# Kernel optimization log

Hardware: AMD Instinct MI355X
Metric: run time of the kernel (lower is better)

## Reference

```python
"""One layer of a hybrid decoder trunk with parallel head groups (Hymba-style), followed by the final RMSNorm.

Inputs:
  x   (BATCH, SEQ, D_MODEL) float32  residual stream
  mem (BATCH, MEM_LEN, D_MODEL) float32  fixed memory tokens
  plus learned parameters (see setup_inputs).
Output: (BATCH, SEQ, D_MODEL).

Per layer:
  1. x += W_out( concat[ norm(dilated-window attention heads), norm(short gated conv channels) ] ),
     with both head groups cut from ONE combined input projection of rmsnorm(x).
  2. x += 4-head cross-attention from rmsnorm(x) into rmsnorm(mem).
  3. x += squared-ReLU MLP(rmsnorm(x)).
Then a final RMSNorm.
"""
import math
import jax, jax.numpy as jnp
from jax import lax

D_MODEL = 1024
BATCH = 8
SEQ = 4096
DEPTH = 1

MEM_LEN = 256
ATT_WIDTH = D_MODEL // 2
HEAD_DIM = 64
N_ATT_HEADS = ATT_WIDTH // HEAD_DIM
CONV_WIDTH = D_MODEL - ATT_WIDTH
CONV_K = 3
DILATED_PATTERNS = ((128, 1), (512, 4), (2048, 16))
N_MEM_HEADS = 4
MEM_HEAD_DIM = D_MODEL // N_MEM_HEADS
D_FF = 4 * D_MODEL
NORM_EPS = 1e-6
NEG_INF = -1e30
IN_COLS = 3 * ATT_WIDTH + 3 * CONV_WIDTH


def rms_norm(x, g):
    xf = x.astype(jnp.float32)
    y = xf * lax.rsqrt(jnp.mean(xf * xf, axis=-1, keepdims=True) + NORM_EPS)
    return (y * g.astype(jnp.float32)).astype(x.dtype)


def dilated_window_attention(q, k, v, window, dilation):
    """Causal dilated sliding-window attention, NoPE.
    q, k, v: (B, S, H, E). Query t attends to keys t - j*dilation, j = 0..window//dilation.
    Keys are gathered by stride: positions are regrouped by residue mod dilation, giving
    subsequences on which the pattern is a plain causal band of window//dilation steps,
    evaluated as banded blocks (current block + previous block).
    Returns output (B, S, H, E) and log softmax denominator (B, S, H) in float32."""
    b, s, h, e = q.shape
    steps = window // dilation
    span = steps * dilation
    s_pad = -(-s // span) * span
    nb = s_pad // span
    pad = ((0, 0), (0, s_pad - s), (0, 0), (0, 0))

    def blocks(t):
        return jnp.pad(t, pad).reshape(b, nb, steps, dilation, h, e)

    def with_prev(t):
        prev = jnp.pad(t, ((0, 0), (1, 0), (0, 0), (0, 0), (0, 0), (0, 0)))[:, :-1]
        return jnp.concatenate([prev, t], axis=2)

    qb = blocks(q)
    kk = with_prev(blocks(k))
    vv = with_prev(blocks(v))
    scale = 1.0 / math.sqrt(e)
    scores = jnp.einsum('bnqrhe,bnkrhe->bnrhqk', qb, kk).astype(jnp.float32) * scale
    i = jnp.arange(steps)[:, None]
    j = jnp.arange(2 * steps)[None, :]
    band = (j >= i) & (j <= i + steps)
    has_prev = (jnp.arange(nb) > 0)[:, None, None]
    valid = band[None] & (has_prev | (j[None] >= steps))
    scores = jnp.where(valid[None, :, None, None], scores, NEG_INF)
    lse = jax.nn.logsumexp(scores, axis=-1)
    p = jnp.exp(scores - lse[..., None]).astype(v.dtype)
    o = jnp.einsum('bnrhqk,bnkrhe->bnqrhe', p, vv)
    o = o.reshape(b, s_pad, h, e)[:, :s]
    lse = jnp.transpose(lse, (0, 1, 4, 2, 3)).reshape(b, s_pad, h)[:, :s]
    return o, lse


def short_gated_conv(bg, cg, xc, conv_w):
    """y = B * causal_depthwise_conv3(C * x); inputs (B, S, CONV_WIDTH), conv_w (CONV_K, CONV_WIDTH)."""
    u = cg * xc
    up = jnp.pad(u, ((0, 0), (CONV_K - 1, 0), (0, 0)))
    s = u.shape[1]
    conv = sum(up[:, tap:tap + s] * conv_w[tap] for tap in range(CONV_K))
    return bg * conv


def hybrid_mixer(h, w_in, conv_w, g_attn_out, g_conv_out, w_out):
    b, s, _ = h.shape
    proj = h @ w_in
    q, k, v, bg, cg, xc = jnp.split(proj, 6, axis=-1)
    q = q.reshape(b, s, N_ATT_HEADS, HEAD_DIM)
    k = k.reshape(b, s, N_ATT_HEADS, HEAD_DIM)
    v = v.reshape(b, s, N_ATT_HEADS, HEAD_DIM)
    outs, lses = [], []
    for window, dilation in DILATED_PATTERNS:
        o, lse = dilated_window_attention(q, k, v, window, dilation)
        outs.append(o)
        lses.append(lse)
    mix_w = jax.nn.softmax(jnp.stack(lses, axis=0), axis=0)
    attn = jnp.einsum('pbsh,pbshe->bshe', mix_w, jnp.stack(outs, axis=0).astype(jnp.float32))
    attn = attn.astype(h.dtype).reshape(b, s, ATT_WIDTH)
    conv = short_gated_conv(bg, cg, xc, conv_w)
    merged = jnp.concatenate([rms_norm(attn, g_attn_out), rms_norm(conv, g_conv_out)], axis=-1)
    return merged @ w_out


def memory_cross_attention(h, mem_n, w_q_mem, w_kv_mem, w_o_mem):
    b, s, _ = h.shape
    q = (h @ w_q_mem).reshape(b, s, N_MEM_HEADS, MEM_HEAD_DIM)
    kv = mem_n @ w_kv_mem
    k, v = jnp.split(kv, 2, axis=-1)
    k = k.reshape(b, MEM_LEN, N_MEM_HEADS, MEM_HEAD_DIM)
    v = v.reshape(b, MEM_LEN, N_MEM_HEADS, MEM_HEAD_DIM)
    scores = jnp.einsum('bshe,bmhe->bhsm', q, k).astype(jnp.float32) / math.sqrt(MEM_HEAD_DIM)
    p = jax.nn.softmax(scores, axis=-1).astype(v.dtype)
    o = jnp.einsum('bhsm,bmhe->bshe', p, v).reshape(b, s, D_MODEL)
    return o @ w_o_mem


def squared_relu_mlp(h, w_up, w_down):
    a = jax.nn.relu(h @ w_up)
    return (a * a) @ w_down


def setup_inputs(seed: int = 0) -> dict:
    key = jax.random.key(seed)
    ks = jax.random.split(key, 17)
    f32 = jnp.float32

    def dense(k, fan_in, shape, gain=1.0):
        return jax.random.normal(k, shape, f32) * (gain * fan_in ** -0.5)

    def gain(k, n):
        return 1.0 + 0.02 * jax.random.normal(k, (n,), f32)

    return {
        "x": jax.random.normal(ks[0], (BATCH, SEQ, D_MODEL), f32),
        "mem": jax.random.normal(ks[1], (BATCH, MEM_LEN, D_MODEL), f32),
        "g_mix": gain(ks[2], D_MODEL),
        "w_in": dense(ks[3], D_MODEL, (D_MODEL, IN_COLS)),
        "conv_w": dense(ks[4], CONV_K, (CONV_K, CONV_WIDTH)),
        "g_attn_out": gain(ks[5], ATT_WIDTH),
        "g_conv_out": gain(ks[6], CONV_WIDTH),
        "w_out": dense(ks[7], D_MODEL, (D_MODEL, D_MODEL), 0.5),
        "g_xattn": gain(ks[8], D_MODEL),
        "g_mem": gain(ks[9], D_MODEL),
        "w_q_mem": dense(ks[10], D_MODEL, (D_MODEL, D_MODEL)),
        "w_kv_mem": dense(ks[11], D_MODEL, (D_MODEL, 2 * D_MODEL)),
        "w_o_mem": dense(ks[12], D_MODEL, (D_MODEL, D_MODEL), 0.5),
        "g_mlp": gain(ks[13], D_MODEL),
        "w_up": dense(ks[14], D_MODEL, (D_MODEL, D_FF)),
        "w_down": dense(ks[15], D_FF, (D_FF, D_MODEL), 0.5),
        "g_final": gain(ks[16], D_MODEL),
    }


def reference(x, mem, g_mix, w_in, conv_w, g_attn_out, g_conv_out, w_out,
              g_xattn, g_mem, w_q_mem, w_kv_mem, w_o_mem,
              g_mlp, w_up, w_down, g_final):
    for _ in range(DEPTH):
        x = x + hybrid_mixer(rms_norm(x, g_mix), w_in, conv_w, g_attn_out, g_conv_out, w_out)
        x = x + memory_cross_attention(rms_norm(x, g_xattn), rms_norm(mem, g_mem),
                                       w_q_mem, w_kv_mem, w_o_mem)
        x = x + squared_relu_mlp(rms_norm(x, g_mlp), w_up, w_down)
    return rms_norm(x, g_final)
```

## Files before the change

### kernel.hip

```cpp
#include <hip/hip_runtime.h>
#include <hip/hip_cooperative_groups.h>
#include <cstdio>
#include <cstdint>
namespace cg = cooperative_groups;

#ifndef N_LAUNCHES
#define N_LAUNCHES 1
#endif
#ifndef NAIVE_ATTN
#define NAIVE_ATTN 0
#endif

namespace pg8 {
#define PG8_LAS __attribute__((address_space(3)))
typedef unsigned short bf16_t;
typedef short bf16x8 __attribute__((ext_vector_type(8)));
typedef float f32x4 __attribute__((ext_vector_type(4)));
typedef unsigned u32x4 __attribute__((ext_vector_type(4)));
constexpr int BM = 256, BK = 64, HALF = 128, HTB = HALF * BK * 2  , STAGE_BYTES = 8 * HTB, NXCD = 8, WGM = 8;

__host__ __device__ __forceinline__ int lds_byte(int r, int c) { const int st = (r >> 4) * 2 + (c >> 5), rr = r & 15, cc = c & 31, ob = rr * 64 + cc * 2; return st * 1024 + (ob ^ (((ob >> 9) & 1) << 5)); }
__host__ __device__ __forceinline__ void stage_rc(int b, int& R, int& C) { const int st = b / 1024, sb = b % 1024, swz = sb ^ (((sb >> 9) & 1) << 5); R = (st >> 1) * 16 + swz / 64; C = (st & 1) * 32 + (swz % 64) / 2; }
__host__ __device__ __forceinline__ int perm32(int rho) { const int n = rho >> 4, i = rho & 15; return 8 * (i >> 2) + 4 * n + (i & 3); }

struct Unit { int pm, pn; const char* a; const char* b; };
struct Gemm { int K, lda, ldb; };

struct StaticOrder {
    int nM, nN, nwg, G, c;
    __host__ __device__ void init(int M, int N, int G_, int c_) { nM = M / BM; nN = N / BM; nwg = nM * nN; G = G_; c = c_; }
    __host__ __device__ bool next(int i, Unit& u) const {
        const long L = (long)i * G + c; if (L >= nwg) return false;
        int wgid = (int)L; { const int q = nwg / NXCD, r = nwg % NXCD, xcd = wgid % NXCD, off = wgid / NXCD; wgid = (xcd < r ? xcd * (q + 1) : r * (q + 1) + (xcd - r) * q) + off; }
        const int nig = WGM * nN, gid = wgid / nig, fm = gid * WGM, gsz = (nM - fm) < WGM ? (nM - fm) : WGM;
        u.pm = fm + ((wgid % nig) % gsz); u.pn = (wgid % nig) / gsz; return true;
    }
};
__device__ __forceinline__ unsigned cvt_pk_bf16(float lo, float hi) { unsigned r; asm volatile("v_cvt_pk_bf16_f32 %0, %1, %2" : "=v"(r) : "v"(lo), "v"(hi)); return r; }

__device__ __forceinline__ u32x4 pack8(f32x4 v0, f32x4 v1) { u32x4 w; w.x = cvt_pk_bf16(v0[0], v0[1]); w.y = cvt_pk_bf16(v0[2], v0[3]); w.z = cvt_pk_bf16(v1[0], v1[1]); w.w = cvt_pk_bf16(v1[2], v1[3]); return w; }
__device__ __forceinline__ float sum16(const float* sp) { const f32x4 a = *(const f32x4*)sp, b = *(const f32x4*)(sp + 4), c = *(const f32x4*)(sp + 8), d = *(const f32x4*)(sp + 12);
    return ((a[0] + a[1]) + (a[2] + a[3])) + ((b[0] + b[1]) + (b[2] + b[3])) + ((c[0] + c[1]) + (c[2] + c[3])) + ((d[0] + d[1]) + (d[2] + d[3])); }

struct EpiStore {
    static constexpr bool PERM = true, AFTER_DRAIN = false;
    bf16_t* O; int ldc; int npn_scaled; float scale0;
    __device__ __forceinline__ void operator()(f32x4 (&acc)[2][2][4][2], const Unit& u, int wr, int wc, int fr, int fq) const {
        const int row0 = u.pm * BM + wr * 64 + fr, col0 = u.pn * BM + wc * 32 + 8 * fq;
        const float sc = (u.pn < npn_scaled) ? scale0 : 1.0f;
#pragma unroll
        for (int ai = 0; ai < 2; ++ai)
#pragma unroll
            for (int m = 0; m < 4; ++m) { bf16_t* rowp = O + (size_t)(row0 + ai * HALF + m * 16) * ldc + col0;
#pragma unroll
                for (int bj = 0; bj < 2; ++bj) *(u32x4*)(rowp + bj * HALF) = pack8(acc[ai][bj][m][0] * sc, acc[ai][bj][m][1] * sc); }
    }
};
template <bool BASE_BF16> struct EpiResid {
    static constexpr bool PERM = true, AFTER_DRAIN = false;
    const void* base; float* out; bf16_t* xb; float* SS;
    __device__ __forceinline__ void operator()(f32x4 (&acc)[2][2][4][2], const Unit& u, int wr, int wc, int fr, int fq) const {
        const int row0 = u.pm * BM + wr * 64 + fr, col0 = u.pn * BM + wc * 32 + 8 * fq;
#pragma unroll
        for (int ai = 0; ai < 2; ++ai)
#pragma unroll
            for (int m = 0; m < 4; ++m) { const int row = row0 + ai * HALF + m * 16; float ss = 0.f;
#pragma unroll
                for (int bj = 0; bj < 2; ++bj) { const size_t off = (size_t)row * 1024 + col0 + bj * HALF;
                    f32x4 b0, b1;
                    if (BASE_BF16) { const u32x4 w = *(const u32x4*)((const bf16_t*)base + off);
                        b0 = (f32x4){__uint_as_float(w.x << 16), __uint_as_float(w.x & 0xffff0000u), __uint_as_float(w.y << 16), __uint_as_float(w.y & 0xffff0000u)};
                        b1 = (f32x4){__uint_as_float(w.z << 16), __uint_as_float(w.z & 0xffff0000u), __uint_as_float(w.w << 16), __uint_as_float(w.w & 0xffff0000u)}; }
                    else { b0 = *(const f32x4*)((const float*)base + off); b1 = *(const f32x4*)((const float*)base + off + 4); }
                    const f32x4 v0 = acc[ai][bj][m][0] + b0, v1 = acc[ai][bj][m][1] + b1;
                    if (out) { *(f32x4*)(out + off) = v0; *(f32x4*)(out + off + 4) = v1; }
                    if (xb) *(u32x4*)(xb + off) = pack8(v0, v1);
                    ss += ((v0[0] * v0[0] + v0[1] * v0[1]) + (v0[2] * v0[2] + v0[3] * v0[3])) + ((v1[0] * v1[0] + v1[1] * v1[1]) + (v1[2] * v1[2] + v1[3] * v1[3])); }
                if (SS) { ss += __shfl_xor(ss, 16); ss += __shfl_xor(ss, 32); if (fq == 0) SS[(size_t)row * 16 + u.pn * 4 + wc] = ss; }
                asm volatile("" ::: "memory"); }
    }
};
struct EpiRelu2 {
    static constexpr bool PERM = true, AFTER_DRAIN = false;
    const float* SS; bf16_t* O;
    __device__ __forceinline__ void operator()(f32x4 (&acc)[2][2][4][2], const Unit& u, int wr, int wc, int fr, int fq) const {
        const int row0 = u.pm * BM + wr * 64 + fr, col0 = u.pn * BM + wc * 32 + 8 * fq;
#pragma unroll
        for (int ai = 0; ai < 2; ++ai)
#pragma unroll
            for (int m = 0; m < 4; ++m) { const int row = row0 + ai * HALF + m * 16;
                const float rs = 1.0f / sqrtf(sum16(SS + (size_t)row * 16) * (1.0f / 1024.0f) + 1e-6f);
                bf16_t* rowp = O + (size_t)row * 4096 + col0;
#pragma unroll
                for (int bj = 0; bj < 2; ++bj) { f32x4 v0 = acc[ai][bj][m][0] * rs, v1 = acc[ai][bj][m][1] * rs;
#pragma unroll
                    for (int e = 0; e < 4; ++e) { const float a = fmaxf(v0[e], 0.f), b = fmaxf(v1[e], 0.f); v0[e] = a * a; v1[e] = b * b; }
                    *(u32x4*)(rowp + bj * HALF) = pack8(v0, v1); } }
    }
};
struct EpiSoftmax {
    static constexpr bool PERM = true, AFTER_DRAIN = false;
    const float* SS; bf16_t* P; PG8_LAS float* xch;
    __device__ __forceinline__ void operator()(f32x4 (&acc)[2][2][4][2], const Unit& u, int wr, int wc, int fr, int fq) const {
        const int row0 = u.pm * BM + wr * 64 + fr, col0 = u.pn * BM + wc * 32 + 8 * fq;
        float mw[2][4];
#pragma unroll
        for (int ai = 0; ai < 2; ++ai)
#pragma unroll
            for (int m = 0; m < 4; ++m) { const int row = row0 + ai * HALF + m * 16; const int rl = ai * HALF + wr * 64 + m * 16 + fr;
                const float sc = (1.0f / sqrtf(sum16(SS + (size_t)row * 16) * (1.0f / 1024.0f) + 1e-6f)) * (0.0625f * 1.4426950408889634f);
                float mx = -3.0e38f;
#pragma unroll
                for (int bj = 0; bj < 2; ++bj)
#pragma unroll
                    for (int n = 0; n < 2; ++n) { f32x4 v = acc[ai][bj][m][n] * sc; acc[ai][bj][m][n] = v; mx = fmaxf(mx, fmaxf(fmaxf(v[0], v[1]), fmaxf(v[2], v[3]))); }
                mx = fmaxf(mx, __shfl_xor(mx, 16)); mx = fmaxf(mx, __shfl_xor(mx, 32));
                float l = 0.f;
#pragma unroll
                for (int bj = 0; bj < 2; ++bj)
#pragma unroll
                    for (int n = 0; n < 2; ++n) { f32x4 v = acc[ai][bj][m][n];
#pragma unroll
                        for (int e = 0; e < 4; ++e) { v[e] = exp2f(v[e] - mx); l += v[e]; }
                        acc[ai][bj][m][n] = v; }
                l += __shfl_xor(l, 16); l += __shfl_xor(l, 32);
                mw[ai][m] = mx;
                if (fq == 0) { xch[rl * 8 + wc * 2] = mx; xch[rl * 8 + wc * 2 + 1] = l; } }
        asm volatile("s_waitcnt lgkmcnt(0)\n\ts_barrier" ::: "memory");
#pragma unroll
        for (int ai = 0; ai < 2; ++ai)
#pragma unroll
            for (int m = 0; m < 4; ++m) { const int row = row0 + ai * HALF + m * 16; const int rl = ai * HALF + wr * 64 + m * 16 + fr;
                const f32x4 x0 = *(const PG8_LAS f32x4*)(xch + rl * 8), x1 = *(const PG8_LAS f32x4*)(xch + rl * 8 + 4);
                const float M = fmaxf(fmaxf(x0[0], x0[2]), fmaxf(x1[0], x1[2]));
                const float L = (x0[1] * exp2f(x0[0] - M) + x0[3] * exp2f(x0[2] - M)) + (x1[1] * exp2f(x1[0] - M) + x1[3] * exp2f(x1[2] - M));
                const float fac = exp2f(mw[ai][m] - M) / L;
                bf16_t* rowp = P + (size_t)row * 1024 + col0;
#pragma unroll
                for (int bj = 0; bj < 2; ++bj) *(u32x4*)(rowp + bj * HALF) = pack8(acc[ai][bj][m][0] * fac, acc[ai][bj][m][1] * fac); }
        asm volatile("s_waitcnt lgkmcnt(0)" ::: "memory");
    }
};

// ... 193 lines not shown
constexpr int NB = 8, SEQ = 4096, DM = 1024, MTOK = NB * SEQ, MEMLEN = 256, MMEM = NB * MEMLEN, INC = 3072, FF = 4096, AW = 512;
constexpr float EPS = 1e-6f, LOG2E = 1.4426950408889634f;
constexpr int NWAVES = 8;
constexpr size_t MiB = 1u << 20;
constexpr size_t WS_WIN = 1 * MiB, WS_WOUT = 7 * MiB, WS_WQS = 9 * MiB, WS_WKV = 11 * MiB, WS_WO = 15 * MiB, WS_WUP = 17 * MiB, WS_WDN = 25 * MiB;
constexpr size_t WS_MEMN = 33 * MiB, WS_KV = 37 * MiB, WS_MT = 45 * MiB, WS_NT = 61 * MiB, WS_SS1 = 77 * MiB, WS_SS2 = 79 * MiB;
constexpr size_t WS_H1 = 96 * MiB;
constexpr size_t WS_PROJ = 160 * MiB;
constexpr size_t WS_MRG = 352 * MiB;
constexpr size_t WS_HID = 96 * MiB;
constexpr size_t WS_LSE = 82 * MiB;
constexpr size_t WS_OP01 = 96 * MiB;
constexpr size_t WS_OP2 = 416 * MiB;
constexpr size_t WS_END = 448 * MiB;
constexpr int RING_BYTES = 131072, XCH_OFF = RING_BYTES, LDS_BYTES = RING_BYTES + 8192 + 4096;

#define LAS __attribute__((address_space(3)))
typedef unsigned short bf16;
typedef float f32x4 __attribute__((ext_vector_type(4)));
typedef unsigned u32x4 __attribute__((ext_vector_type(4)));
typedef unsigned u32x2 __attribute__((ext_vector_type(2)));
#define LDS_WAIT() asm volatile("s_waitcnt lgkmcnt(0)" ::: "memory")
__device__ __forceinline__ unsigned f2bf(float f) { unsigned u = __builtin_bit_cast(unsigned, f); return (u + 0x7fffu + ((u >> 16) & 1u)) >> 16; }
__device__ __forceinline__ unsigned pk2(float lo, float hi) { return f2bf(lo) | (f2bf(hi) << 16); }
__device__ __forceinline__ float bf2f(unsigned v) { return __uint_as_float(v << 16); }
__device__ __forceinline__ float wave_sum(float v) {
#pragma unroll
    for (int o = 1; o < 64; o <<= 1) v += __shfl_xor(v, o);
    return v;
}

__device__ __forceinline__ void p0_transpose_item(const float* W, int K, int N, bf16* WT, const float* gain, LAS float* scr, int item, int lane) {
    const int nblk = N / 32, kb = item / nblk, nb = item % nblk, k0 = 64 * kb, n0 = 32 * nb;
#pragma unroll 8
    for (int i = 0; i < 32; ++i) { const int kk = 2 * i + (lane >> 5); const float g = gain ? gain[k0 + kk] : 1.0f; scr[kk * 33 + (lane & 31)] = W[(size_t)(k0 + kk) * N + n0 + (lane & 31)] * g; }
    LDS_WAIT(); asm volatile("" ::: "memory");
    const int c = lane & 7;
#pragma unroll
    for (int j = 0; j < 4; ++j) { const int n = (lane >> 3) + 8 * j; const LAS float* s = scr + (8 * c) * 33 + n;
        u32x4 o; o.x = pk2(s[0 * 33], s[1 * 33]); o.y = pk2(s[2 * 33], s[3 * 33]); o.z = pk2(s[4 * 33], s[5 * 33]); o.w = pk2(s[6 * 33], s[7 * 33]);
        *(u32x4*)(WT + (size_t)(n0 + n) * K + k0 + 8 * c) = o; }
    LDS_WAIT(); asm volatile("" ::: "memory");
}
__device__ __forceinline__ void rms_row_to_bf16(const float* xrow, const float* g, bf16* orow, int lane) {
    const f32x4* xr = (const f32x4*)xrow + lane; const f32x4* gr = (const f32x4*)g + lane;
    f32x4 v[4]; float s = 0.f;
#pragma unroll
    for (int j = 0; j < 4; ++j) { v[j] = xr[64 * j]; s += (v[j][0] * v[j][0] + v[j][1] * v[j][1]) + (v[j][2] * v[j][2] + v[j][3] * v[j][3]); }
    const float rs = 1.0f / sqrtf(wave_sum(s) * (1.0f / 1024.0f) + EPS);
    u32x2* o8 = (u32x2*)orow + lane;
#pragma unroll
    for (int j = 0; j < 4; ++j) { const f32x4 gv = gr[64 * j]; u32x2 o; o.x = pk2(v[j][0] * rs * gv[0], v[j][1] * rs * gv[1]); o.y = pk2(v[j][2] * rs * gv[2], v[j][3] * rs * gv[3]); o8[64 * j] = o; }
}

struct Args { const float* in[17]; float* out; unsigned char* ws; int ph_lo, ph_hi; };
enum { I_X = 0, I_MEM, I_GMIX, I_WIN, I_CONVW, I_GATT, I_GCONV, I_WOUT, I_GX, I_GMEM, I_WQ, I_WKV, I_WO, I_GMLP, I_WUP, I_WDN, I_GFIN };

__device__ __forceinline__ void p0_prologue(const Args& a, LAS unsigned char* lds, int gw, int NGW, int wave, int lane) {
    unsigned char* ws = a.ws;
    LAS float* scr = (LAS float*)(lds + wave * 16384);
    constexpr int I_IN = 16 * 96, I_OUT = 16 * 32, I_KV = 16 * 64, I_O = 16 * 32, I_UP = 16 * 128, I_DN = 64 * 32;
    constexpr int NITEMS = I_IN + I_OUT + I_KV + I_O + I_UP + I_DN;
    for (int it = gw; it < NITEMS; it += NGW) {
        int r = it;
        if (r < I_IN) { p0_transpose_item(a.in[I_WIN], 1024, 3072, (bf16*)(ws + WS_WIN), nullptr, scr, r, lane); continue; } r -= I_IN;
        if (r < I_OUT) { p0_transpose_item(a.in[I_WOUT], 1024, 1024, (bf16*)(ws + WS_WOUT), nullptr, scr, r, lane); continue; } r -= I_OUT;
        if (r < I_KV) { p0_transpose_item(a.in[I_WKV], 1024, 2048, (bf16*)(ws + WS_WKV), nullptr, scr, r, lane); continue; } r -= I_KV;
        if (r < I_O) { p0_transpose_item(a.in[I_WO], 1024, 1024, (bf16*)(ws + WS_WO), nullptr, scr, r, lane); continue; } r -= I_O;
        if (r < I_UP) { p0_transpose_item(a.in[I_WUP], 1024, 4096, (bf16*)(ws + WS_WUP), a.in[I_GMLP], scr, r, lane); continue; } r -= I_UP;
        p0_transpose_item(a.in[I_WDN], 4096, 1024, (bf16*)(ws + WS_WDN), nullptr, scr, r, lane);
    }
    for (int c = gw; c < 1024; c += NGW) { const float g = a.in[I_GX][c]; const f32x4* wr_ = (const f32x4*)(a.in[I_WQ] + (size_t)c * 1024) + lane; u32x2* o8 = (u32x2*)((bf16*)(ws + WS_WQS) + (size_t)c * 1024) + lane;
#pragma unroll
        for (int j = 0; j < 4; ++j) { const f32x4 v = wr_[64 * j]; u32x2 o; o.x = pk2(v[0] * g, v[1] * g); o.y = pk2(v[2] * g, v[3] * g); o8[64 * j] = o; } }
    for (int m = gw; m < MMEM; m += NGW) rms_row_to_bf16(a.in[I_MEM] + (size_t)m * 1024, a.in[I_GMEM], (bf16*)(ws + WS_MEMN) + (size_t)m * 1024, lane);
    for (int m = gw; m < MTOK; m += NGW) rms_row_to_bf16(a.in[I_X] + (size_t)m * 1024, a.in[I_GMIX], (bf16*)(ws + WS_H1) + (size_t)m * 1024, lane);
}

__device__ __forceinline__ void unpack8(const u32x4 w, float (&f)[8]) {
#pragma unroll
    for (int i = 0; i < 4; ++i) { f[2 * i] = __uint_as_float(w[i] << 16); f[2 * i + 1] = __uint_as_float(w[i] & 0xffff0000u); }
}
__device__ __forceinline__ void conv_part(const bf16* proj, const float* conv_w, const float* g_c, bf16* merged, int token, int lane) {
    const int t = token & (SEQ - 1); const bf16* prow = proj + (size_t)token * INC; const int c0 = 8 * lane;
    float bg[8], cg0[8], xc0[8], cg1[8], xc1[8], cg2[8], xc2[8];
    unpack8(*(const u32x4*)(prow + 1536 + c0), bg); unpack8(*(const u32x4*)(prow + 2048 + c0), cg0); unpack8(*(const u32x4*)(prow + 2560 + c0), xc0);
    const u32x4 z = {0u, 0u, 0u, 0u};
    unpack8(t >= 1 ? *(const u32x4*)(prow - INC + 2048 + c0) : z, cg1); unpack8(t >= 1 ? *(const u32x4*)(prow - INC + 2560 + c0) : z, xc1);
    unpack8(t >= 2 ? *(const u32x4*)(prow - 2 * INC + 2048 + c0) : z, cg2); unpack8(t >= 2 ? *(const u32x4*)(prow - 2 * INC + 2560 + c0) : z, xc2);
    float y[8]; float ss = 0.f;
#pragma unroll
    for (int e = 0; e < 8; ++e) { const float w0 = conv_w[c0 + e], w1 = conv_w[512 + c0 + e], w2 = conv_w[1024 + c0 + e];
        y[e] = bg[e] * (w0 * (cg2[e] * xc2[e]) + w1 * (cg1[e] * xc1[e]) + w2 * (cg0[e] * xc0[e])); ss += y[e] * y[e]; }
    const float rs = 1.0f / sqrtf(wave_sum(ss) * (1.0f / 512.0f) + EPS);
    u32x4 o;
#pragma unroll
    for (int i = 0; i < 4; ++i) o[i] = pk2(y[2 * i] * rs * g_c[c0 + 2 * i], y[2 * i + 1] * rs * g_c[c0 + 2 * i + 1]);
    *(u32x4*)(merged + (size_t)token * 1024 + 512 + c0) = o;
}
__device__ __forceinline__ void p2_naive(const bf16* proj, const float* conv_w, const float* g_a, const float* g_c, bf16* merged, int gw, int NGW, int lane) {
    for (int token = gw; token < MTOK; token += NGW) {
        const int t = token & (SEQ - 1); const bf16* prow = proj + (size_t)token * INC;
        float oh[8]; float ssa = 0.f;
#pragma unroll
        for (int h = 0; h < 8; ++h) {
            const float q = bf2f(prow[h * 64 + lane]);
            float m = -1.0e30f, l = 0.f, o = 0.f;
#pragma unroll 1
            for (int p = 0; p < 3; ++p) {
// ... 110 lines not shown
        const float rs = 1.0f / sqrtf(tot * (1.0f / 512.0f) + EPS);
        const size_t token = (size_t)b * SEQ + base_t + 16 * r32;
        bf16* mrow = merged + token * 1024 + h * 64 + 4 * hi;
        const float* gp = g_a + h * 64 + 4 * hi;
#pragma unroll
        for (int g4 = 0; g4 < 4; ++g4) {
            const f32x4 ga = *(const f32x4*)(gp + 8 * g4), gb = *(const f32x4*)(gp + 32 + 8 * g4);
            u32x2 wa, wb;
            wa.x = pg8::cvt_pk_bf16(o0[4 * g4] * rs * ga[0], o0[4 * g4 + 1] * rs * ga[1]); wa.y = pg8::cvt_pk_bf16(o0[4 * g4 + 2] * rs * ga[2], o0[4 * g4 + 3] * rs * ga[3]);
            wb.x = pg8::cvt_pk_bf16(o1[4 * g4] * rs * gb[0], o1[4 * g4 + 1] * rs * gb[1]); wb.y = pg8::cvt_pk_bf16(o1[4 * g4 + 2] * rs * gb[2], o1[4 * g4 + 3] * rs * gb[3]);
            *(u32x2*)(mrow + 8 * g4) = wa; *(u32x2*)(mrow + 32 + 8 * g4) = wb;
        }
#pragma unroll 1
        for (int k = 0; k < 4; ++k) conv_part(proj, conv_w, g_c, merged, (int)((size_t)b * SEQ + base_t + 16 * (wave * 4 + k)), lane);
    }
}

constexpr int P2_UNITS = 3072, P2_KIMG = 0, P2_VIMG = 49152;
struct P2Unit { const bf16* pb; int h, p, dil, r, m0; size_t tokbase; };
__device__ __forceinline__ P2Unit p2_decode(int L, const bf16* proj) {
    P2Unit u; const int xcd = L & 7, idx = L >> 3, b = idx / 48, rem = idx % 48, uu = rem & 15; u.p = rem >> 4; u.h = xcd;
    const int dsh = 2 * u.p; u.dil = 1 << dsh; const int chunk = uu & ((16 >> dsh) - 1); u.r = uu >> (4 - dsh); u.m0 = chunk * 256;
    u.pb = proj + (size_t)b * SEQ * INC; u.tokbase = (size_t)b * SEQ; return u;
}
__device__ __forceinline__ void p2a_attn(const bf16* proj, bf16* op01, bf16* op2, float* lse, LAS unsigned char* lds, int G, int bx, int wave, int tid) {
    const int lane = tid & 63, r32 = lane & 31, hi = lane >> 5;
    const int vr_off = (4 * hi + ((lane & 15) >> 2)) * 64 + ((lane >> 4) & 1) * 32 + (lane & 3) * 8;
    u32x4 kreg[6], vreg[6]; bf16x8 qn[4];
#define P2A_ISSUE(LL) do { const P2Unit un = p2_decode((LL), proj); \
        { const bf16* qrow = un.pb + (size_t)((un.m0 + 32 * wave + r32) * un.dil + un.r) * INC + un.h * 64 + hi * 8; \
          _Pragma("unroll") for (int d0 = 0; d0 < 4; ++d0) qn[d0] = *(const bf16x8*)(qrow + d0 * 16); } \
        _Pragma("unroll") for (int j = 0; j < 6; ++j) { const int q = tid + 512 * j, row = q >> 3, ch = q & 7; const int pos = max(un.m0 - 128 + row, 0); \
          const bf16* kp = un.pb + (size_t)(pos * un.dil + un.r) * INC + 512 + un.h * 64 + ch * 8; kreg[j] = *(const u32x4*)kp; vreg[j] = *(const u32x4*)(kp + 512); } } while (0)
    int L = bx;
    if (L < P2_UNITS) P2A_ISSUE(L);
#pragma unroll 1
    for (; L < P2_UNITS; L += G) {
        const P2Unit u = p2_decode(L, proj);
        __syncthreads();
#pragma unroll
        for (int j = 0; j < 6; ++j) { const int q = tid + 512 * j, row = q >> 3, ch = q & 7;
            *(LAS u32x4*)(lds + P2_KIMG + row * 128 + ((ch ^ (row & 7)) * 16)) = kreg[j];
            *(LAS u32x4*)(lds + P2_VIMG + (row >> 5) * 4096 + (ch >> 2) * 2048 + (row & 31) * 64 + (ch & 3) * 16) = vreg[j]; }
        bf16x8 qf[4];
#pragma unroll
        for (int d0 = 0; d0 < 4; ++d0) qf[d0] = qn[d0];
        __syncthreads();
        if (L + G < P2_UNITS) P2A_ISSUE(L + G);
        f32x16 pt[5];
#pragma unroll
        for (int j = 0; j < 5; ++j) {
            const int kt = wave + j;
            if (u.m0 - 128 + 32 * kt >= 0) {
                const LAS unsigned char* kb = lds + P2_KIMG + kt * 4096 + r32 * 128;
#pragma unroll
                for (int i = 0; i < 16; ++i) pt[j][i] = 0.f;
#pragma unroll
                for (int d0 = 0; d0 < 4; ++d0) { const bf16x8 kf = *(const LAS bf16x8*)(kb + (((2 * d0 + hi) ^ (r32 & 7)) * 16)); pt[j] = __builtin_amdgcn_mfma_f32_32x32x16_bf16(kf, qf[d0], pt[j], 0, 0, 0); }
            } else {
#pragma unroll
                for (int i = 0; i < 16; ++i) pt[j][i] = -1.0e30f;
            }
        }
#pragma unroll
        for (int i = 0; i < 16; ++i) { const int kk = (i & 3) + 8 * (i >> 2) + 4 * hi;
            pt[0][i] = (kk >= r32) ? pt[0][i] : -1.0e30f;
            pt[4][i] = (kk <= r32) ? pt[4][i] : -1.0e30f; }
        float mxa = fmaxf(pt[0][0], pt[1][0]), mxb = fmaxf(pt[2][0], pt[3][0]), mxc = pt[4][0];
#pragma unroll
        for (int i = 1; i < 16; ++i) { mxa = fmaxf(mxa, fmaxf(pt[0][i], pt[1][i])); mxb = fmaxf(mxb, fmaxf(pt[2][i], pt[3][i])); mxc = fmaxf(mxc, pt[4][i]); }
        const float m_run = swap32_max(fmaxf(fmaxf(mxa, mxb), mxc));
        float la = 0.f, lb = 0.f;
#pragma unroll
        for (int j = 0; j < 5; ++j)
#pragma unroll
            for (int i = 0; i < 16; i += 2) { pt[j][i] = __builtin_amdgcn_exp2f(pt[j][i] - m_run); pt[j][i + 1] = __builtin_amdgcn_exp2f(pt[j][i + 1] - m_run); la += pt[j][i]; lb += pt[j][i + 1]; }
        float l = la + lb;
        f32x16 o0, o1;
#pragma unroll
        for (int i = 0; i < 16; ++i) { o0[i] = 0.f; o1[i] = 0.f; }
#pragma unroll
        for (int j = 0; j < 5; ++j) {
            const int kt = wave + j;
            if (u.m0 - 128 + 32 * kt >= 0) {
                const bf16x8 pf0 = packp(pt[j], 0), pf1 = packp(pt[j], 8);
                const LAS unsigned char* vb = lds + P2_VIMG + kt * 4096 + vr_off;
#pragma unroll
                for (int ks = 0; ks < 2; ++ks) {
                    const s16x4 a0 = vtr(vb + ks * 1024), a1 = vtr(vb + ks * 1024 + 512), b0 = vtr(vb + 2048 + ks * 1024), b1 = vtr(vb + 2048 + ks * 1024 + 512);
                    const bf16x8 v0 = {a0[0], a0[1], a0[2], a0[3], a1[0], a1[1], a1[2], a1[3]}, v1 = {b0[0], b0[1], b0[2], b0[3], b1[0], b1[1], b1[2], b1[3]};
                    o0 = __builtin_amdgcn_mfma_f32_32x32x16_bf16(v0, ks ? pf1 : pf0, o0, 0, 0, 0);
                    o1 = __builtin_amdgcn_mfma_f32_32x32x16_bf16(v1, ks ? pf1 : pf0, o1, 0, 0, 0);
                }
            }
        }
        l = swap32_sum(l);
        const float inv = 1.0f / l;
        const size_t token = u.tokbase + (size_t)(u.m0 + 32 * wave + r32) * u.dil + u.r;
        bf16* orow = (u.p == 2 ? op2 : op01 + (size_t)u.p * MTOK * AW) + token * AW + u.h * 64 + 4 * hi;
#pragma unroll
        for (int g4 = 0; g4 < 4; ++g4) {
            u32x2 wa, wb;
            wa.x = pg8::cvt_pk_bf16(o0[4 * g4] * inv, o0[4 * g4 + 1] * inv); wa.y = pg8::cvt_pk_bf16(o0[4 * g4 + 2] * inv, o0[4 * g4 + 3] * inv);
            wb.x = pg8::cvt_pk_bf16(o1[4 * g4] * inv, o1[4 * g4 + 1] * inv); wb.y = pg8::cvt_pk_bf16(o1[4 * g4 + 2] * inv, o1[4 * g4 + 3] * inv);
            *(u32x2*)(orow + 8 * g4) = wa; *(u32x2*)(orow + 32 + 8 * g4) = wb;
        }
        if (hi == 0) lse[((size_t)u.p * MTOK + token) * 8 + u.h] = m_run + __builtin_amdgcn_logf(l);
    }
#undef P2A_ISSUE
}
__device__ __forceinline__ void p3_merge(const bf16* proj, const bf16* op01, const bf16* op2, const float* lse, const float* conv_w, const float* g_a, const float* g_c, bf16* merged, int gw, int NGW, int lane) {
#pragma unroll 1
    for (int token = gw; token < MTOK; token += NGW) {
        const int hh = lane >> 3, c0 = 8 * lane;
        const float l0 = lse[(size_t)token * 8 + hh], l1 = lse[((size_t)MTOK + token) * 8 + hh], l2 = lse[((size_t)2 * MTOK + token) * 8 + hh];
        const float mx = fmaxf(l0, fmaxf(l1, l2));
        float w0 = __builtin_amdgcn_exp2f(l0 - mx), w1 = __builtin_amdgcn_exp2f(l1 - mx), w2 = __builtin_amdgcn_exp2f(l2 - mx);
        const float winv = 1.0f / (w0 + w1 + w2); w0 *= winv; w1 *= winv; w2 *= winv;
        float a0[8], a1[8], a2[8];
        unpack8(*(const u32x4*)(op01 + (size_t)token * AW + c0), a0); unpack8(*(const u32x4*)(op01 + ((size_t)MTOK + token) * AW + c0), a1); unpack8(*(const u32x4*)(op2 + (size_t)token * AW + c0), a2);
        float y[8]; float ss = 0.f;
#pragma unroll
        for (int e = 0; e < 8; ++e) { y[e] = w0 * a0[e] + w1 * a1[e] + w2 * a2[e]; ss += y[e] * y[e]; }
        const float rs = 1.0f / sqrtf(wave_sum(ss) * (1.0f / 512.0f) + EPS);
        u32x4 o;
#pragma unroll
        for (int i = 0; i < 4; ++i) o[i] = pk2(y[2 * i] * rs * g_a[c0 + 2 * i], y[2 * i + 1] * rs * g_a[c0 + 2 * i + 1]);
        *(u32x4*)(merged + (size_t)token * 1024 + c0) = o;
        conv_part(proj, conv_w, g_c, merged, token, lane);
    }
}
__device__ __forceinline__ void p8_final(float* out, const float* g, int gw, int NGW, int lane) {
    for (int m = gw; m < MTOK; m += NGW) {
        f32x4* xr = (f32x4*)(out + (size_t)m * 1024) + lane; const f32x4* gr = (const f32x4*)g + lane;
        f32x4 v[4]; float s = 0.f;
#pragma unroll
        for (int j = 0; j < 4; ++j) { v[j] = xr[64 * j]; s += (v[j][0] * v[j][0] + v[j][1] * v[j][1]) + (v[j][2] * v[j][2] + v[j][3] * v[j][3]); }
        const float rs = 1.0f / sqrtf(wave_sum(s) * (1.0f / 1024.0f) + EPS);
#pragma unroll
        for (int j = 0; j < 4; ++j) xr[64 * j] = v[j] * rs * gr[64 * j];
    }
}
// ... 70 lines not shown
constexpr int CW_PANEL = 4096;
#ifndef DUP_PHASE
#define DUP_PHASE -1
#endif
#define NREP(k) ((k) == DUP_PHASE ? 2 : 1)
__global__ void __launch_bounds__(NWAVES * 64, 2) mega(Args a) {
    extern __shared__ __attribute__((aligned(16))) unsigned char lds_raw[];
    LAS unsigned char* lds = (LAS unsigned char*)lds_raw;
    const int wave = __builtin_amdgcn_readfirstlane((int)threadIdx.x >> 6);
#define LANE() ({ int t_ = threadIdx.x; asm volatile("" : "+v"(t_)); t_ & 63; })
    const int G = gridDim.x, bx = blockIdx.x;
    const int gw = bx * NWAVES + wave, NGW = G * NWAVES;
    unsigned char* ws = a.ws;
    const int lo = a.ph_lo, hi = a.ph_hi;
    if (lo < 0) cg::this_grid().sync();
    volatile LAS unsigned* MISC = (volatile LAS unsigned*)(lds + XCH_OFF + 8192);
    if (threadIdx.x < 64) MISC[threadIdx.x] = 0u;
    __syncthreads();
    XcdBarrier bar; bar.bar = (unsigned*)ws; bar.x = 0; bar.st = nullptr;
    if (hi - lo > 1) bar = xcd_barrier_post((unsigned*)ws, MISC + 8);
#define IN(k) (lo <= (k) && (k) < hi)
#define SEAM(k) do { if (IN(k) && IN((k) + 1)) xcd_barrier(bar); } while (0)
    bf16* const H1 = (bf16*)(ws + WS_H1); bf16* const PROJ = (bf16*)(ws + WS_PROJ); bf16* const MRG = (bf16*)(ws + WS_MRG); bf16* const HID = (bf16*)(ws + WS_HID);
    bf16* const KV = (bf16*)(ws + WS_KV); bf16* const MT = (bf16*)(ws + WS_MT); bf16* const NT = (bf16*)(ws + WS_NT);
    float* const SS1 = (float*)(ws + WS_SS1); float* const SS2 = (float*)(ws + WS_SS2);

    enum { PH_PRO = 0, PH_PROJ, PH_ATTN, PH_MERGE, PH_WOUT, PH_S, PH_PN, PH_UP, PH_DOWN, PH_FINAL };
    bf16* const OP01 = (bf16*)(ws + WS_OP01); bf16* const OP2 = (bf16*)(ws + WS_OP2); float* const LSE = (float*)(ws + WS_LSE);
    if (IN(PH_PRO)) for (int rep = 0; rep < NREP(PH_PRO); ++rep) { p0_prologue(a, lds, gw, NGW, wave, LANE()); __syncthreads(); }
    SEAM(PH_PRO);
    if (IN(PH_PROJ)) for (int rep = 0; rep < NREP(PH_PROJ); ++rep) {
        { pg8::Gemm g{1024, 1024, 1024}; SchedStd S; S.init(H1, 1024, ws + WS_WIN, 1024, MTOK, INC, G, bx); pg8::EpiStore E{PROJ, INC, 2, 0.125f * LOG2E};
          pg8::gemm_phase<pg8::EpiStore, SchedStd, true, true>(lds, g, S, E); }
        { pg8::Gemm g{1024, 1024, 1024}; SchedStd S; S.init(ws + WS_MEMN, 1024, ws + WS_WKV, 1024, MMEM, 2048, G, bx); pg8::EpiStore E{KV, 2048, 0, 1.0f};
          pg8::gemm_phase<pg8::EpiStore, SchedStd, true, true>(lds, g, S, E); }
    }
    SEAM(PH_PROJ);
    if (IN(PH_ATTN)) for (int rep = 0; rep < NREP(PH_ATTN); ++rep) {
        int k256 = 256; asm volatile("" : "+s"(k256));
        { pg8::Gemm g{k256, 2048, 1024}; SchedMt S{G, bx, (const char*)KV, (const char*)(ws + WS_WQS)}; pg8::EpiStore E{MT, 1024, 0, 1.0f};
          pg8::gemm_phase<pg8::EpiStore, SchedMt, true, true>(lds, g, S, E); }
        { pg8::Gemm g{k256, 1024, 2048}; SchedNt S{G, bx, (const char*)KV, (const char*)(ws + WS_WO)}; pg8::EpiStore E{NT, 1024, 0, 1.0f};
          pg8::gemm_phase<pg8::EpiStore, SchedNt, true, true>(lds, g, S, E); }
#if NAIVE_ATTN
        p2_naive(PROJ, a.in[I_CONVW], a.in[I_GATT], a.in[I_GCONV], MRG, gw, NGW, LANE());
#else
        { int t_ = threadIdx.x; asm volatile("" : "+v"(t_)); p2a_attn(PROJ, OP01, OP2, LSE, lds, G, bx, wave, t_); }
#endif
    }
    SEAM(PH_ATTN);
#if !NAIVE_ATTN
    if (IN(PH_MERGE)) for (int rep = 0; rep < NREP(PH_MERGE); ++rep) p3_merge(PROJ, OP01, OP2, LSE, a.in[I_CONVW], a.in[I_GATT], a.in[I_GCONV], MRG, gw, NGW, LANE());
#endif
    SEAM(PH_MERGE);
    if (IN(PH_WOUT)) for (int rep = 0; rep < NREP(PH_WOUT); ++rep) { pg8::Gemm g{1024, 1024, 1024}; SchedStd S; S.init(MRG, 1024, ws + WS_WOUT, 1024, MTOK, 1024, G, bx); pg8::EpiResid<false> E{a.in[I_X], nullptr, H1, SS1};
        pg8::gemm_phase<pg8::EpiResid<false>, SchedStd, true, true>(lds, g, S, E); }
    SEAM(PH_WOUT);
    if (IN(PH_S)) for (int rep = 0; rep < NREP(PH_S); ++rep) { pg8::Gemm g{1024, 1024, 1024}; SchedStd S; S.init(H1, 1024, MT, 1024, MTOK, 1024, G, bx, 4, (size_t)1024 * 1024 * 2); pg8::EpiSoftmax E{SS1, PROJ, (LAS float*)(lds + XCH_OFF)};
        pg8::gemm_phase<pg8::EpiSoftmax, SchedStd, true, true>(lds, g, S, E); }
    SEAM(PH_S);
    if (IN(PH_PN)) { pg8::Gemm g{1024, 1024, 1024}; SchedStd S; S.init(PROJ, 1024, NT, 1024, MTOK, 1024, G, bx, 4, (size_t)1024 * 1024 * 2); pg8::EpiResid<true> E{H1, nullptr, MRG, SS2};
        pg8::gemm_phase<pg8::EpiResid<true>, SchedStd, true, true>(lds, g, S, E); }
    SEAM(PH_PN);
    if (IN(PH_UP)) for (int rep = 0; rep < NREP(PH_UP); ++rep) { pg8::Gemm g{1024, 1024, 1024}; SchedStd S; S.init(MRG, 1024, ws + WS_WUP, 1024, MTOK, FF, G, bx); pg8::EpiRelu2 E{SS2, HID};
        pg8::gemm_phase<pg8::EpiRelu2, SchedStd, true, true>(lds, g, S, E); }
    SEAM(PH_UP);
    const bool fuse_final = (G == 256) && IN(PH_DOWN) && IN(PH_FINAL);
    if (IN(PH_DOWN)) { pg8::Gemm g{4096, 4096, 4096}; SchedStd S; S.init(HID, 4096, ws + WS_WDN, 4096, MTOK, 1024, G, bx);
        if (fuse_final) { pg8::EpiFinal E{MRG, a.out, a.in[I_GFIN], (unsigned*)(ws + WS_SS1), (unsigned*)ws + CW_PANEL, (LAS float*)(lds + XCH_OFF)};
            pg8::gemm_phase<pg8::EpiFinal, SchedStd, true, true>(lds, g, S, E); }
        else { pg8::EpiResid<true> E{MRG, a.out, nullptr, nullptr};
            pg8::gemm_phase<pg8::EpiResid<true>, SchedStd, true, true>(lds, g, S, E); } }
    if (!fuse_final) {
        SEAM(PH_DOWN);
        if (IN(PH_FINAL)) p8_final(a.out, a.in[I_GFIN], gw, NGW, LANE());
    }
#undef IN
#undef SEAM
}

extern "C" void kernel_launch(void* const* d_in, const int* in_sizes, int n_in, void* d_out, int out_size, void* d_ws, size_t ws_size, hipStream_t stream) {
    static int grid = 0;
    if (grid == 0) {
        if (n_in != 17 || in_sizes[0] != MTOK * DM || out_size != MTOK * DM || ws_size < WS_END) { fprintf(stderr, "kernel_launch: unexpected shapes (n_in %d, in0 %d, out %d, ws %zu); nothing launched\n", n_in, n_in > 0 ? in_sizes[0] : -1, out_size, ws_size); grid = -1; return; }
        int dev = 0, cus = 0, per_cu = 0;
        if (hipGetDevice(&dev) != hipSuccess || hipDeviceGetAttribute(&cus, hipDeviceAttributeMultiprocessorCount, dev) != hipSuccess) { grid = -1; return; }
// ... 20 lines not shown
```

Before: 1.207 ms.

## Batch epilogue loads, rebalance attention units, vectorize prologue, reshuffle phase contents

The residual epilogue now issues all base loads for a half-tile before it does any math. The softmax and relu2 epilogues compute per-row RMS scales with vectorized loads and shuffles instead of sixteen scalar loads per row. The prologue uses vector loads for the weight transposes and a two-row RMSNorm routine that half of the waves run first. Attention units are statically assigned per XCD with a custom balanced schedule, and K fragments are preloaded before the MFMAs. Phases are regrouped so the memory KV projection runs with attention and the cross-attention folding GEMMs run with the merge, which changes where grid barriers fall and risks new imbalance.

```diff
diff --git a/kernel.hip b/kernel.hip
--- a/kernel.hip
+++ b/kernel.hip
@@ -42,6 +42,17 @@
 __device__ __forceinline__ float sum16(const float* sp) { const f32x4 a = *(const f32x4*)sp, b = *(const f32x4*)(sp + 4), c = *(const f32x4*)(sp + 8), d = *(const f32x4*)(sp + 12);
     return ((a[0] + a[1]) + (a[2] + a[3])) + ((b[0] + b[1]) + (b[2] + b[3])) + ((c[0] + c[1]) + (c[2] + c[3])) + ((d[0] + d[1]) + (d[2] + d[3])); }
 
+__device__ __forceinline__ void row_scales(const float* SS, int row0, int fq, float (&rs)[2][4]) {
+    f32x4 t[2][4];
+#pragma unroll
+    for (int ai = 0; ai < 2; ++ai)
+#pragma unroll
+        for (int m = 0; m < 4; ++m) t[ai][m] = *(const f32x4*)(SS + (size_t)(row0 + ai * HALF + m * 16) * 16 + fq * 4);
+#pragma unroll
+    for (int ai = 0; ai < 2; ++ai)
+#pragma unroll
+        for (int m = 0; m < 4; ++m) { float s = (t[ai][m][0] + t[ai][m][1]) + (t[ai][m][2] + t[ai][m][3]); s += __shfl_xor(s, 16); s += __shfl_xor(s, 32); rs[ai][m] = 1.0f / sqrtf(s * (1.0f / 1024.0f) + 1e-6f); }
+}
 struct EpiStore {
     static constexpr bool PERM = true, AFTER_DRAIN = false;
     bf16_t* O; int ldc; int npn_scaled; float scale0;
@@ -62,22 +73,30 @@
     __device__ __forceinline__ void operator()(f32x4 (&acc)[2][2][4][2], const Unit& u, int wr, int wc, int fr, int fq) const {
         const int row0 = u.pm * BM + wr * 64 + fr, col0 = u.pn * BM + wc * 32 + 8 * fq;
 #pragma unroll
-        for (int ai = 0; ai < 2; ++ai)
+        for (int ai = 0; ai < 2; ++ai) {
+            u32x4 wb[4][2]; f32x4 fb[4][2][2];
+#pragma unroll
+            for (int m = 0; m < 4; ++m)
+#pragma unroll
+                for (int bj = 0; bj < 2; ++bj) { const size_t off = (size_t)(row0 + ai * HALF + m * 16) * 1024 + col0 + bj * HALF;
+                    if (BASE_BF16) wb[m][bj] = *(const u32x4*)((const bf16_t*)base + off);
+                    else { fb[m][bj][0] = *(const f32x4*)((const float*)base + off); fb[m][bj][1] = *(const f32x4*)((const float*)base + off + 4); } }
 #pragma unroll
             for (int m = 0; m < 4; ++m) { const int row = row0 + ai * HALF + m * 16; float ss = 0.f;
 #pragma unroll
                 for (int bj = 0; bj < 2; ++bj) { const size_t off = (size_t)row * 1024 + col0 + bj * HALF;
                     f32x4 b0, b1;
-                    if (BASE_BF16) { const u32x4 w = *(const u32x4*)((const bf16_t*)base + off);
+                    if (BASE_BF16) { const u32x4 w = wb[m][bj];
                         b0 = (f32x4){__uint_as_float(w.x << 16), __uint_as_float(w.x & 0xffff0000u), __uint_as_float(w.y << 16), __uint_as_float(w.y & 0xffff0000u)};
                         b1 = (f32x4){__uint_as_float(w.z << 16), __uint_as_float(w.z & 0xffff0000u), __uint_as_float(w.w << 16), __uint_as_float(w.w & 0xffff0000u)}; }
-                    else { b0 = *(const f32x4*)((const float*)base + off); b1 = *(const f32x4*)((const float*)base + off + 4); }
+                    else { b0 = fb[m][bj][0]; b1 = fb[m][bj][1]; }
                     const f32x4 v0 = acc[ai][bj][m][0] + b0, v1 = acc[ai][bj][m][1] + b1;
                     if (out) { *(f32x4*)(out + off) = v0; *(f32x4*)(out + off + 4) = v1; }
                     if (xb) *(u32x4*)(xb + off) = pack8(v0, v1);
                     ss += ((v0[0] * v0[0] + v0[1] * v0[1]) + (v0[2] * v0[2] + v0[3] * v0[3])) + ((v1[0] * v1[0] + v1[1] * v1[1]) + (v1[2] * v1[2] + v1[3] * v1[3])); }
-                if (SS) { ss += __shfl_xor(ss, 16); ss += __shfl_xor(ss, 32); if (fq == 0) SS[(size_t)row * 16 + u.pn * 4 + wc] = ss; }
-                asm volatile("" ::: "memory"); }
+                if (SS) { ss += __shfl_xor(ss, 16); ss += __shfl_xor(ss, 32); if (fq == 0) SS[(size_t)row * 16 + u.pn * 4 + wc] = ss; } }
+            asm volatile("" ::: "memory");
+        }
     }
 };
 struct EpiRelu2 {
@@ -85,11 +104,12 @@
     const float* SS; bf16_t* O;
     __device__ __forceinline__ void operator()(f32x4 (&acc)[2][2][4][2], const Unit& u, int wr, int wc, int fr, int fq) const {
         const int row0 = u.pm * BM + wr * 64 + fr, col0 = u.pn * BM + wc * 32 + 8 * fq;
+        float rsv[2][4]; row_scales(SS, row0, fq, rsv);
 #pragma unroll
         for (int ai = 0; ai < 2; ++ai)
 #pragma unroll
             for (int m = 0; m < 4; ++m) { const int row = row0 + ai * HALF + m * 16;
-                const float rs = 1.0f / sqrtf(sum16(SS + (size_t)row * 16) * (1.0f / 1024.0f) + 1e-6f);
+                const float rs = rsv[ai][m];
                 bf16_t* rowp = O + (size_t)row * 4096 + col0;
 #pragma unroll
                 for (int bj = 0; bj < 2; ++bj) { f32x4 v0 = acc[ai][bj][m][0] * rs, v1 = acc[ai][bj][m][1] * rs;
@@ -104,11 +124,12 @@
     __device__ __forceinline__ void operator()(f32x4 (&acc)[2][2][4][2], const Unit& u, int wr, int wc, int fr, int fq) const {
         const int row0 = u.pm * BM + wr * 64 + fr, col0 = u.pn * BM + wc * 32 + 8 * fq;
         float mw[2][4];
+        float rsv[2][4]; row_scales(SS, row0, fq, rsv);
 #pragma unroll
         for (int ai = 0; ai < 2; ++ai)
 #pragma unroll
-            for (int m = 0; m < 4; ++m) { const int row = row0 + ai * HALF + m * 16; const int rl = ai * HALF + wr * 64 + m * 16 + fr;
-                const float sc = (1.0f / sqrtf(sum16(SS + (size_t)row * 16) * (1.0f / 1024.0f) + 1e-6f)) * (0.0625f * 1.4426950408889634f);
+            for (int m = 0; m < 4; ++m) { const int rl = ai * HALF + wr * 64 + m * 16 + fr;
+                const float sc = rsv[ai][m] * (0.0625f * 1.4426950408889634f);
                 float mx = -3.0e38f;
 #pragma unroll
                 for (int bj = 0; bj < 2; ++bj)
@@ -368,8 +389,12 @@
 
 __device__ __forceinline__ void p0_transpose_item(const float* W, int K, int N, bf16* WT, const float* gain, LAS float* scr, int item, int lane) {
     const int nblk = N / 32, kb = item / nblk, nb = item % nblk, k0 = 64 * kb, n0 = 32 * nb;
-#pragma unroll 8
-    for (int i = 0; i < 32; ++i) { const int kk = 2 * i + (lane >> 5); const float g = gain ? gain[k0 + kk] : 1.0f; scr[kk * 33 + (lane & 31)] = W[(size_t)(k0 + kk) * N + n0 + (lane & 31)] * g; }
+    f32x4 v[8];
+#pragma unroll
+    for (int i = 0; i < 8; ++i) v[i] = *(const f32x4*)(W + (size_t)(k0 + 8 * i + (lane >> 3)) * N + n0 + 4 * (lane & 7));
+#pragma unroll
+    for (int i = 0; i < 8; ++i) { const int kk = 8 * i + (lane >> 3); const float g = gain ? gain[k0 + kk] : 1.0f; LAS float* d = scr + kk * 33 + 4 * (lane & 7);
+        d[0] = v[i][0] * g; d[1] = v[i][1] * g; d[2] = v[i][2] * g; d[3] = v[i][3] * g; }
     LDS_WAIT(); asm volatile("" ::: "memory");
     const int c = lane & 7;
 #pragma unroll
@@ -392,11 +417,34 @@
 struct Args { const float* in[17]; float* out; unsigned char* ws; int ph_lo, ph_hi; };
 enum { I_X = 0, I_MEM, I_GMIX, I_WIN, I_CONVW, I_GATT, I_GCONV, I_WOUT, I_GX, I_GMEM, I_WQ, I_WKV, I_WO, I_GMLP, I_WUP, I_WDN, I_GFIN };
 
+__device__ __forceinline__ void p0_rows(const Args& a, int gw, int NGW, int lane) {
+    const float* X = a.in[I_X]; const float* g = a.in[I_GMIX]; bf16* H1 = (bf16*)(a.ws + WS_H1);
+    const f32x4* gr = (const f32x4*)g + lane;
+#pragma unroll 1
+    for (int m = gw; m < MTOK; m += 2 * NGW) {
+        const int m2 = m + NGW; const bool has2 = m2 < MTOK;
+        const f32x4* x0 = (const f32x4*)(X + (size_t)m * 1024) + lane; const f32x4* x1 = (const f32x4*)(X + (size_t)(has2 ? m2 : m) * 1024) + lane;
+        f32x4 v[4], w[4]; float s0 = 0.f, s1 = 0.f;
+#pragma unroll
+        for (int j = 0; j < 4; ++j) { v[j] = x0[64 * j]; w[j] = x1[64 * j]; }
+#pragma unroll
+        for (int j = 0; j < 4; ++j) { s0 += (v[j][0] * v[j][0] + v[j][1] * v[j][1]) + (v[j][2] * v[j][2] + v[j][3] * v[j][3]); s1 += (w[j][0] * w[j][0] + w[j][1] * w[j][1]) + (w[j][2] * w[j][2] + w[j][3] * w[j][3]); }
+#pragma unroll
+        for (int o = 1; o < 64; o <<= 1) { s0 += __shfl_xor(s0, o); s1 += __shfl_xor(s1, o); }
+        const float r0 = 1.0f / sqrtf(s0 * (1.0f / 1024.0f) + EPS), r1 = 1.0f / sqrtf(s1 * (1.0f / 1024.0f) + EPS);
+        u32x2* o0 = (u32x2*)(H1 + (size_t)m * 1024) + lane; u32x2* o1 = (u32x2*)(H1 + (size_t)m2 * 1024) + lane;
+#pragma unroll
+        for (int j = 0; j < 4; ++j) { const f32x4 gv = gr[64 * j]; u32x2 o; o.x = pk2(v[j][0] * r0 * gv[0], v[j][1] * r0 * gv[1]); o.y = pk2(v[j][2] * r0 * gv[2], v[j][3] * r0 * gv[3]); o0[64 * j] = o;
+            if (has2) { u32x2 p; p.x = pk2(w[j][0] * r1 * gv[0], w[j][1] * r1 * gv[1]); p.y = pk2(w[j][2] * r1 * gv[2], w[j][3] * r1 * gv[3]); o1[64 * j] = p; } }
+    }
+}
 __device__ __forceinline__ void p0_prologue(const Args& a, LAS unsigned char* lds, int gw, int NGW, int wave, int lane) {
     unsigned char* ws = a.ws;
     LAS float* scr = (LAS float*)(lds + wave * 16384);
     constexpr int I_IN = 16 * 96, I_OUT = 16 * 32, I_KV = 16 * 64, I_O = 16 * 32, I_UP = 16 * 128, I_DN = 64 * 32;
     constexpr int NITEMS = I_IN + I_OUT + I_KV + I_O + I_UP + I_DN;
+    const bool rows_first = (wave & 1) != 0;
+    if (rows_first) p0_rows(a, gw, NGW, lane);
     for (int it = gw; it < NITEMS; it += NGW) {
         int r = it;
         if (r < I_IN) { p0_transpose_item(a.in[I_WIN], 1024, 3072, (bf16*)(ws + WS_WIN), nullptr, scr, r, lane); continue; } r -= I_IN;
@@ -410,7 +458,7 @@
 #pragma unroll
         for (int j = 0; j < 4; ++j) { const f32x4 v = wr_[64 * j]; u32x2 o; o.x = pk2(v[0] * g, v[1] * g); o.y = pk2(v[2] * g, v[3] * g); o8[64 * j] = o; } }
     for (int m = gw; m < MMEM; m += NGW) rms_row_to_bf16(a.in[I_MEM] + (size_t)m * 1024, a.in[I_GMEM], (bf16*)(ws + WS_MEMN) + (size_t)m * 1024, lane);
-    for (int m = gw; m < MTOK; m += NGW) rms_row_to_bf16(a.in[I_X] + (size_t)m * 1024, a.in[I_GMIX], (bf16*)(ws + WS_H1) + (size_t)m * 1024, lane);
+    if (!rows_first) p0_rows(a, gw, NGW, lane);
 }
 
 __device__ __forceinline__ void unpack8(const u32x4 w, float (&f)[8]) {
@@ -587,10 +635,15 @@
           _Pragma("unroll") for (int d0 = 0; d0 < 4; ++d0) qn[d0] = *(const bf16x8*)(qrow + d0 * 16); } \
         _Pragma("unroll") for (int j = 0; j < 6; ++j) { const int q = tid + 512 * j, row = q >> 3, ch = q & 7; const int pos = max(un.m0 - 128 + row, 0); \
           const bf16* kp = un.pb + (size_t)(pos * un.dil + un.r) * INC + 512 + un.h * 64 + ch * 8; kreg[j] = *(const u32x4*)kp; vreg[j] = *(const u32x4*)(kp + 512); } } while (0)
-    int L = bx;
-    if (L < P2_UNITS) P2A_ISSUE(L);
+    const int xcd_ = bx & 7, cl = bx >> 3;
+    const bool g256 = (G == 256);
+    const int ncl = g256 ? 32 : (G + 7 - xcd_) / 8;
+    const int cnt = g256 ? (cl < 8 ? 9 : 13) : (384 - cl + ncl - 1) / ncl;
+#define P2A_IDX(k) ((g256 && (k) >= 9) ? 288 + 24 * ((k) - 9) + (cl - 8) : ncl * (k) + cl)
+    if (cnt > 0) P2A_ISSUE(P2A_IDX(0) * 8 + xcd_);
 #pragma unroll 1
-    for (; L < P2_UNITS; L += G) {
+    for (int k = 0; k < cnt; ++k) {
+        const int L = P2A_IDX(k) * 8 + xcd_;
         const P2Unit u = p2_decode(L, proj);
         __syncthreads();
 #pragma unroll
@@ -601,7 +654,7 @@
 #pragma unroll
         for (int d0 = 0; d0 < 4; ++d0) qf[d0] = qn[d0];
         __syncthreads();
-        if (L + G < P2_UNITS) P2A_ISSUE(L + G);
+        if (k + 1 < cnt) P2A_ISSUE(P2A_IDX(k + 1) * 8 + xcd_);
         f32x16 pt[5];
 #pragma unroll
         for (int j = 0; j < 5; ++j) {
@@ -610,8 +663,11 @@
                 const LAS unsigned char* kb = lds + P2_KIMG + kt * 4096 + r32 * 128;
 #pragma unroll
                 for (int i = 0; i < 16; ++i) pt[j][i] = 0.f;
-#pragma unroll
-                for (int d0 = 0; d0 < 4; ++d0) { const bf16x8 kf = *(const LAS bf16x8*)(kb + (((2 * d0 + hi) ^ (r32 & 7)) * 16)); pt[j] = __builtin_amdgcn_mfma_f32_32x32x16_bf16(kf, qf[d0], pt[j], 0, 0, 0); }
+                bf16x8 kf[4];
+#pragma unroll
+                for (int d0 = 0; d0 < 4; ++d0) kf[d0] = *(const LAS bf16x8*)(kb + (((2 * d0 + hi) ^ (r32 & 7)) * 16));
+#pragma unroll
+                for (int d0 = 0; d0 < 4; ++d0) pt[j] = __builtin_amdgcn_mfma_f32_32x32x16_bf16(kf[d0], qf[d0], pt[j], 0, 0, 0);
             } else {
 #pragma unroll
                 for (int i = 0; i < 16; ++i) pt[j][i] = -1.0e30f;
@@ -663,6 +719,7 @@
         if (hi == 0) lse[((size_t)u.p * MTOK + token) * 8 + u.h] = m_run + __builtin_amdgcn_logf(l);
     }
 #undef P2A_ISSUE
+#undef P2A_IDX
 }
 __device__ __forceinline__ void p3_merge(const bf16* proj, const bf16* op01, const bf16* op2, const float* lse, const float* conv_w, const float* g_a, const float* g_c, bf16* merged, int gw, int NGW, int lane) {
 #pragma unroll 1
@@ -799,26 +856,22 @@
     if (IN(PH_PROJ)) for (int rep = 0; rep < NREP(PH_PROJ); ++rep) {
         { pg8::Gemm g{1024, 1024, 1024}; SchedStd S; S.init(H1, 1024, ws + WS_WIN, 1024, MTOK, INC, G, bx); pg8::EpiStore E{PROJ, INC, 2, 0.125f * LOG2E};
           pg8::gemm_phase<pg8::EpiStore, SchedStd, true, true>(lds, g, S, E); }
+    }
+    SEAM(PH_PROJ);
+    if (IN(PH_ATTN)) for (int rep = 0; rep < NREP(PH_ATTN); ++rep) {
         { pg8::Gemm g{1024, 1024, 1024}; SchedStd S; S.init(ws + WS_MEMN, 1024, ws + WS_WKV, 1024, MMEM, 2048, G, bx); pg8::EpiStore E{KV, 2048, 0, 1.0f};
           pg8::gemm_phase<pg8::EpiStore, SchedStd, true, true>(lds, g, S, E); }
-    }
-    SEAM(PH_PROJ);
-    if (IN(PH_ATTN)) for (int rep = 0; rep < NREP(PH_ATTN); ++rep) {
+        { int t_ = threadIdx.x; asm volatile("" : "+v"(t_)); p2a_attn(PROJ, OP01, OP2, LSE, lds, G, bx, wave, t_); }
+    }
+    SEAM(PH_ATTN);
+    if (IN(PH_MERGE)) for (int rep = 0; rep < NREP(PH_MERGE); ++rep) {
         int k256 = 256; asm volatile("" : "+s"(k256));
         { pg8::Gemm g{k256, 2048, 1024}; SchedMt S{G, bx, (const char*)KV, (const char*)(ws + WS_WQS)}; pg8::EpiStore E{MT, 1024, 0, 1.0f};
           pg8::gemm_phase<pg8::EpiStore, SchedMt, true, true>(lds, g, S, E); }
         { pg8::Gemm g{k256, 1024, 2048}; SchedNt S{G, bx, (const char*)KV, (const char*)(ws + WS_WO)}; pg8::EpiStore E{NT, 1024, 0, 1.0f};
           pg8::gemm_phase<pg8::EpiStore, SchedNt, true, true>(lds, g, S, E); }
-#if NAIVE_ATTN
-        p2_naive(PROJ, a.in[I_CONVW], a.in[I_GATT], a.in[I_GCONV], MRG, gw, NGW, LANE());
-#else
-        { int t_ = threadIdx.x; asm volatile("" : "+v"(t_)); p2a_attn(PROJ, OP01, OP2, LSE, lds, G, bx, wave, t_); }
-#endif
-    }
-    SEAM(PH_ATTN);
-#if !NAIVE_ATTN
-    if (IN(PH_MERGE)) for (int rep = 0; rep < NREP(PH_MERGE); ++rep) p3_merge(PROJ, OP01, OP2, LSE, a.in[I_CONVW], a.in[I_GATT], a.in[I_GCONV], MRG, gw, NGW, LANE());
-#endif
+        p3_merge(PROJ, OP01, OP2, LSE, a.in[I_CONVW], a.in[I_GATT], a.in[I_GCONV], MRG, gw, NGW, LANE());
+    }
     SEAM(PH_MERGE);
     if (IN(PH_WOUT)) for (int rep = 0; rep < NREP(PH_WOUT); ++rep) { pg8::Gemm g{1024, 1024, 1024}; SchedStd S; S.init(MRG, 1024, ws + WS_WOUT, 1024, MTOK, 1024, G, bx); pg8::EpiResid<false> E{a.in[I_X], nullptr, H1, SS1};
         pg8::gemm_phase<pg8::EpiResid<false>, SchedStd, true, true>(lds, g, S, E); }
```

Measured after the change: 1.187 ms. No clear change (-1.7%).
